# Performance work log

Hardware: AMD Instinct MI355X
Metric: run time of the kernel (lower is better)

## Reference

```python
"""Interleaved hybrid streaming-encoder trunk (chunk-causal, CHUNK = 64 frames).

Layer i uses token mixer (i mod 2): 0 -> S5 diagonal complex state-space layer,
1 -> RetNet multi-scale retention in its chunkwise-recurrent form. Every layer is
followed by a dense SwiGLU FFN. Pre-RMSNorm before every sub-layer, plain residual
adds, one final RMSNorm.

Inputs : x (BATCH, SEQ, D_MODEL) float32 plus per-layer parameters (stacked over
         the layers that use them).
Output : (BATCH, SEQ, D_MODEL).
"""
import math
import jax, jax.numpy as jnp
from jax import lax


D_MODEL = 1024
BATCH = 4
SEQ = 8192
DEPTH = 2

CHUNK = 64
N_MIXERS = 2
N_S5_LAYERS = (DEPTH + 1) // 2
N_RET_LAYERS = DEPTH // 2

S5_GROUP = 16
S5_GROUPS = D_MODEL // S5_GROUP
S5_STATE = 64
S5_DT_MIN = 1e-3
S5_DT_MAX = 1e-1

RET_QK_DIM = 256
RET_HEADS = D_MODEL // RET_QK_DIM
RET_V_DIM = 2 * RET_QK_DIM
RET_QK_WIDTH = RET_HEADS * RET_QK_DIM
RET_V_WIDTH = RET_HEADS * RET_V_DIM
RET_PROJ_WIDTH = 2 * RET_QK_WIDTH + 2 * RET_V_WIDTH
ROPE_BASE = 10000.0

FFN_HIDDEN = -(-8 * D_MODEL // (3 * 256)) * 256
NORM_EPS = 1e-6


def rmsnorm(x, g):
    xf = x.astype(jnp.float32)
    y = xf * lax.rsqrt(jnp.mean(jnp.square(xf), axis=-1, keepdims=True) + NORM_EPS)
    return (y * g.astype(jnp.float32)).astype(x.dtype)


def swiglu(u, w_gate, w_up, w_down):
    h = jax.nn.silu(u @ w_gate.astype(u.dtype)) * (u @ w_up.astype(u.dtype))
    return h @ w_down.astype(u.dtype)


def _linear_recurrence_combine(e1, e2):
    a1, b1 = e1
    a2, b2 = e2
    return a1 * a2, a2 * b1 + b2


def s5_mixer(u, lam_re, lam_im, log_step, b_re, b_im, c_re, c_im, d, glu_w, glu_b):
    f32 = jnp.float32
    bsz, seq, _ = u.shape
    uf = u.astype(f32).reshape(bsz, seq, S5_GROUPS, S5_GROUP)
    lam = lax.complex(lam_re.astype(f32), lam_im.astype(f32))
    step = jnp.exp(log_step.astype(f32))[:, None]
    lam_bar = jnp.exp(lam * step)
    b = lax.complex(b_re.astype(f32), b_im.astype(f32))
    b_bar = ((lam_bar - 1.0) / lam)[..., None] * b
    bu = jnp.einsum('blgn,gpn->blgp', uf.astype(jnp.complex64), b_bar)
    a = jnp.broadcast_to(lam_bar, (1, seq, S5_GROUPS, S5_STATE))
    _, states = lax.associative_scan(_linear_recurrence_combine, (a, bu), axis=1)
    c = lax.complex(c_re.astype(f32), c_im.astype(f32))
    y = jnp.einsum('gnp,blgp->blgn', c, states).real + d.astype(f32) * uf
    y = jax.nn.gelu(y.reshape(bsz, seq, D_MODEL))
    y = y * jax.nn.sigmoid(y @ glu_w.astype(f32) + glu_b.astype(f32))
    return y.astype(u.dtype)


def _rotary_tables(seq):
    inv_freq = 1.0 / (ROPE_BASE ** jnp.linspace(0.0, 1.0, RET_QK_DIM // 2, dtype=jnp.float32))
    ang = jnp.arange(seq, dtype=jnp.float32)[:, None] * inv_freq[None, :]
    return jnp.cos(ang)[None, :, None, :], jnp.sin(ang)[None, :, None, :]


def _apply_rotary(t, cos, sin):
    t1, t2 = jnp.split(t, 2, axis=-1)
    return jnp.concatenate([t1 * cos - t2 * sin, t1 * sin + t2 * cos], axis=-1)


def retention_mixer(u, w_qkvg, gn_w, w_o):
    f32 = jnp.float32
    bsz, seq, _ = u.shape
    n_chunks = seq // CHUNK
    proj = jnp.matmul(u, w_qkvg.astype(u.dtype)).astype(f32)
    q, k, v, g = jnp.split(proj, [RET_QK_WIDTH, 2 * RET_QK_WIDTH, 2 * RET_QK_WIDTH + RET_V_WIDTH], axis=-1)
    q = q.reshape(bsz, seq, RET_HEADS, RET_QK_DIM)
    k = k.reshape(bsz, seq, RET_HEADS, RET_QK_DIM) * (RET_QK_DIM ** -0.5)
    v = v.reshape(bsz, seq, RET_HEADS, RET_V_DIM)
    cos, sin = _rotary_tables(seq)
    q = _apply_rotary(q, cos, sin)
    k = _apply_rotary(k, cos, sin)

    log_gamma = jnp.log1p(-jnp.exp2(-5.0 - jnp.arange(RET_HEADS, dtype=f32)))
    pos = jnp.arange(CHUNK, dtype=f32)
    intra_decay = jnp.exp(log_gamma[:, None, None] * jnp.abs(pos[:, None] - pos[None, :]))
    q_decay = jnp.exp((pos[:, None] + 1.0) * log_gamma[None, :])
    k_decay = jnp.exp((CHUNK - 1.0 - pos)[:, None] * log_gamma[None, :])
    chunk_decay = jnp.exp(CHUNK * log_gamma)

    def to_chunks(t):
        return t.reshape(bsz, n_chunks, CHUNK, RET_HEADS, t.shape[-1]).swapaxes(0, 1)

    def step(state, qkv):
        qc, kc, vc = qkv
        scores = jnp.einsum('bihd,bjhd->bhij', qc, kc) * intra_decay
        o_intra = jnp.einsum('bhij,bjhe->bihe', scores, vc)
        o_cross = jnp.einsum('bihd,bhde->bihe', qc * q_decay[None, :, :, None], state)
        new_state = state * chunk_decay[None, :, None, None] + jnp.einsum(
            'bjhd,bjhe->bhde', kc * k_decay[None, :, :, None], vc)
        return new_state, o_intra + o_cross

    state0 = jnp.zeros((bsz, RET_HEADS, RET_QK_DIM, RET_V_DIM), f32)
    _, o = lax.scan(step, state0, (to_chunks(q), to_chunks(k), to_chunks(v)))
    o = o.swapaxes(0, 1).reshape(bsz, seq, RET_HEADS, RET_V_DIM)
    mean = jnp.mean(o, axis=-1, keepdims=True)
    var = jnp.mean(jnp.square(o - mean), axis=-1, keepdims=True)
    o = ((o - mean) * lax.rsqrt(var + NORM_EPS)).reshape(bsz, seq, RET_V_WIDTH) * gn_w.astype(f32)
    y = jax.nn.silu(g) * o
    return jnp.matmul(y.astype(u.dtype), w_o.astype(u.dtype))


def setup_inputs(seed: int = 0) -> dict:
    key = jax.random.key(seed)
    ks = jax.random.split(key, 24)
    f32 = jnp.float32
    nrm = lambda k, s, sc: jax.random.normal(k, s, f32) * sc
    x = jax.random.normal(ks[0], (BATCH, SEQ, D_MODEL), f32)

    s5_norm = 1.0 + nrm(ks[1], (N_S5_LAYERS, D_MODEL), 0.02)
    s5_lambda_re = -0.5 + nrm(ks[2], (N_S5_LAYERS, S5_GROUPS, S5_STATE), 0.01)
    s5_lambda_im = (math.pi * jnp.arange(S5_STATE, dtype=f32))[None, None, :] + nrm(
        ks[3], (N_S5_LAYERS, S5_GROUPS, S5_STATE), 0.01)
    s5_log_step = jax.random.uniform(ks[4], (N_S5_LAYERS, S5_GROUPS), f32,
                                     math.log(S5_DT_MIN), math.log(S5_DT_MAX))
    b_scale = (2.0 * S5_GROUP) ** -0.5
    s5_b_re = nrm(ks[5], (N_S5_LAYERS, S5_GROUPS, S5_STATE, S5_GROUP), b_scale)
    s5_b_im = nrm(ks[6], (N_S5_LAYERS, S5_GROUPS, S5_STATE, S5_GROUP), b_scale)
    c_scale = S5_STATE ** -0.5
    s5_c_re = nrm(ks[7], (N_S5_LAYERS, S5_GROUPS, S5_GROUP, S5_STATE), c_scale)
    s5_c_im = nrm(ks[8], (N_S5_LAYERS, S5_GROUPS, S5_GROUP, S5_STATE), c_scale)
    s5_d = nrm(ks[9], (N_S5_LAYERS, S5_GROUPS, S5_GROUP), 1.0)
    s5_glu_w = nrm(ks[10], (N_S5_LAYERS, D_MODEL, D_MODEL), D_MODEL ** -0.5)
    s5_glu_b = nrm(ks[11], (N_S5_LAYERS, D_MODEL), 0.01)

    ret_norm = 1.0 + nrm(ks[12], (N_RET_LAYERS, D_MODEL), 0.02)
    ret_w_qkvg = nrm(ks[13], (N_RET_LAYERS, D_MODEL, RET_PROJ_WIDTH), D_MODEL ** -0.5)
    ret_gn_w = 1.0 + nrm(ks[14], (N_RET_LAYERS, RET_V_WIDTH), 0.02)
    ret_w_o = nrm(ks[15], (N_RET_LAYERS, RET_V_WIDTH, D_MODEL), RET_V_WIDTH ** -0.5)

    ffn_norm = 1.0 + nrm(ks[16], (DEPTH, D_MODEL), 0.02)
    ffn_w_gate = nrm(ks[17], (DEPTH, D_MODEL, FFN_HIDDEN), D_MODEL ** -0.5)
    ffn_w_up = nrm(ks[18], (DEPTH, D_MODEL, FFN_HIDDEN), D_MODEL ** -0.5)
    ffn_w_down = nrm(ks[19], (DEPTH, FFN_HIDDEN, D_MODEL), FFN_HIDDEN ** -0.5)
    final_norm = 1.0 + nrm(ks[20], (D_MODEL,), 0.02)
    return {'x': x, 's5_norm': s5_norm, 's5_lambda_re': s5_lambda_re, 's5_lambda_im': s5_lambda_im,
            's5_log_step': s5_log_step, 's5_b_re': s5_b_re, 's5_b_im': s5_b_im,
            's5_c_re': s5_c_re, 's5_c_im': s5_c_im, 's5_d': s5_d,
            's5_glu_w': s5_glu_w, 's5_glu_b': s5_glu_b,
            'ret_norm': ret_norm, 'ret_w_qkvg': ret_w_qkvg, 'ret_gn_w': ret_gn_w, 'ret_w_o': ret_w_o,
            'ffn_norm': ffn_norm, 'ffn_w_gate': ffn_w_gate, 'ffn_w_up': ffn_w_up,
            'ffn_w_down': ffn_w_down, 'final_norm': final_norm}


def reference(x, s5_norm, s5_lambda_re, s5_lambda_im, s5_log_step, s5_b_re, s5_b_im,
              s5_c_re, s5_c_im, s5_d, s5_glu_w, s5_glu_b,
              ret_norm, ret_w_qkvg, ret_gn_w, ret_w_o,
              ffn_norm, ffn_w_gate, ffn_w_up, ffn_w_down, final_norm):
    for i in range(DEPTH):
        j = i // N_MIXERS
        if i % N_MIXERS == 0:
            x = x + s5_mixer(rmsnorm(x, s5_norm[j]), s5_lambda_re[j], s5_lambda_im[j],
                             s5_log_step[j], s5_b_re[j], s5_b_im[j], s5_c_re[j], s5_c_im[j],
                             s5_d[j], s5_glu_w[j], s5_glu_b[j])
        else:
            x = x + retention_mixer(rmsnorm(x, ret_norm[j]), ret_w_qkvg[j], ret_gn_w[j], ret_w_o[j])
        x = x + swiglu(rmsnorm(x, ffn_norm[i]), ffn_w_gate[i], ffn_w_up[i], ffn_w_down[i])
    return rmsnorm(x, final_norm)
```

## Files before the change

kernel.hip:

```cpp
#include <hip/hip_runtime.h>
#include <hip/hip_cooperative_groups.h>
#include <cstdio>
#include <cstdint>
#define MK_MODE 3
#define LAS __attribute__((address_space(3)))
#define GAS __attribute__((address_space(1)))
namespace mk {
typedef unsigned short bf16;
typedef short bf16x8 __attribute__((ext_vector_type(8)));
typedef short s16x4 __attribute__((ext_vector_type(4)));
typedef float f32x4 __attribute__((ext_vector_type(4)));
typedef unsigned u32x4 __attribute__((ext_vector_type(4)));
typedef unsigned u32x2 __attribute__((ext_vector_type(2)));
typedef __bf16 bf2_t __attribute__((ext_vector_type(2)));
typedef float f2_t __attribute__((ext_vector_type(2)));

constexpr int T = 32768, D = 1024, L = 8192, FF = 2816, PW = 6144, NWAVES = 8, NTHREADS = 512;
constexpr float EPS = 1e-6f;
constexpr float LOG2_ROPE = 13.287712379549449f;

constexpr size_t MiB = (size_t)1 << 20;
constexpr size_t WS_CTL = 0;
constexpr size_t WS_SSQ = 1 * MiB;
constexpr size_t WS_WGLU = 8 * MiB;
// ... 79 lines not shown
    asm volatile("s_waitcnt vmcnt(0)" ::: "memory");
    __syncthreads();
    if (threadIdx.x == 0) {
        unsigned* bar = b.bar;
        __builtin_amdgcn_s_waitcnt(0);
        unsigned nloc = b.st[0], nx = b.st[1];
        if (nloc == 0u) { xcd_barrier_complete(bar, b.x, nloc, nx); b.st[0] = nloc; b.st[1] = nx; }
        const unsigned old = xb_add(&bar[XB_XSUB(b.x)], 1u);
        const unsigned gen = old / nloc;
        if (old + 1u == (gen + 1u) * nloc) {
            __builtin_amdgcn_fence(__ATOMIC_RELEASE, "agent");
            asm volatile("s_waitcnt vmcnt(0)" ::: "memory");
            const unsigned og = xb_add(&bar[XB_TOP], 1u);
            const unsigned tg = og / nx;
            if (og + 1u == (tg + 1u) * nx) xb_add(&bar[XB_TOPGEN], 1u);
            else XB_SPIN(xb_ld(&bar[XB_TOPGEN]) == tg, bar);
            __builtin_amdgcn_fence(__ATOMIC_ACQUIRE, "agent");
            xb_add(&bar[XB_XGEN(b.x)], 1u);
            asm volatile("s_waitcnt vmcnt(0)" ::: "memory");
        } else {
            XB_SPIN(xb_ld(&bar[XB_XGEN(b.x)]) == gen, bar);
            __builtin_amdgcn_fence(__ATOMIC_ACQUIRE, "agent");
            asm volatile("s_waitcnt vmcnt(0)" ::: "memory");
        }
    }
    __syncthreads();
}
}
namespace pg8 {
#define PG8_LAS __attribute__((address_space(3)))
typedef unsigned short bf16_t;
typedef short bf16x8 __attribute__((ext_vector_type(8)));
typedef float f32x4 __attribute__((ext_vector_type(4)));
typedef unsigned u32x4 __attribute__((ext_vector_type(4)));
constexpr int BM = 256, BK = 64, HALF = 128, HTB = HALF * BK * 2  , STAGE_BYTES = 8 * HTB, NXCD = 8, WGM = 8;

__host__ __device__ __forceinline__ int lds_byte(int r, int c) { const int st = (r >> 4) * 2 + (c >> 5), rr = r & 15, cc = c & 31, ob = rr * 64 + cc * 2; return st * 1024 + (ob ^ (((ob >> 9) & 1) << 5)); }
__host__ __device__ __forceinline__ void stage_rc(int b, int& R, int& C) { const int st = b / 1024, sb = b % 1024, swz = sb ^ (((sb >> 9) & 1) << 5); R = (st >> 1) * 16 + swz / 64; C = (st & 1) * 32 + (swz % 64) / 2; }
__host__ __device__ __forceinline__ int perm32(int rho) { const int n = rho >> 4, i = rho & 15; return 8 * (i >> 2) + 4 * n + (i & 3); }

struct Unit { int pm, pn; };
struct Gemm { const bf16_t* A; const bf16_t* Bt; int M, N, K; };

struct StaticOrder {
    int nM, nN, nwg, G, c;
    __host__ __device__ void init(int M, int N, int G_, int c_) { nM = M / BM; nN = N / BM; nwg = nM * nN; G = G_; c = c_; }
    __host__ __device__ bool next(int i, Unit& u) const {
        const long L = (long)i * G + c; if (L >= nwg) return false;
        int wgid = (int)L; { const int q = nwg / NXCD, r = nwg % NXCD, xcd = wgid % NXCD, off = wgid / NXCD; wgid = (xcd < r ? xcd * (q + 1) : r * (q + 1) + (xcd - r) * q) + off; }
        const int nig = WGM * nN, gid = wgid / nig, fm = gid * WGM, gsz = (nM - fm) < WGM ? (nM - fm) : WGM;
        u.pm = fm + ((wgid % nig) % gsz); u.pn = (wgid % nig) / gsz; return true;
    }
    __device__ __forceinline__ void a_ready(const Unit&) const {}
    __device__ __forceinline__ void done(const Unit&) const {}
};

__device__ __forceinline__ unsigned cvt_pk_bf16(float lo, float hi) { unsigned r; asm volatile("v_cvt_pk_bf16_f32 %0, %1, %2" : "=v"(r) : "v"(lo), "v"(hi)); return r; }
typedef float f32x2 __attribute__((ext_vector_type(2)));
template <class Epi, class Sched, bool ALIGN_EPI = false, bool SP2 = false>
__device__ __forceinline__ void gemm_phase(PG8_LAS unsigned char* lds, const Gemm g, const Sched& S, const Epi& E) {
    const int tid = threadIdx.x, wid = __builtin_amdgcn_readfirstlane(tid >> 6), lane = tid & 63, wr = wid >> 2, wc = wid & 3, fr = lane & 15, fq = lane >> 4;
    const int K = g.K, nt = K / BK;
    unsigned voffA[2], voffB[2];
#pragma unroll
    for (int i = 0; i < 2; ++i) { int R, C; stage_rc(tid * 16 + i * 8192, R, C); const int Rb = Epi::PERM ? ((R & ~31) + perm32(R & 31)) : R;
        voffA[i] = (unsigned)(R * K + C) * 2u; voffB[i] = (unsigned)(Rb * K + C) * 2u; }
    const size_t kstep = (size_t)(BK * 2);
    const size_t hstep = (size_t)HALF * K * 2;
    const size_t tstep = 2 * hstep;
    const unsigned ldsw = (unsigned)wid * 1024u;
    const int aoff = lds_byte(wr * 64 + fr, fq * 8), boff = lds_byte(wc * 32 + fr, fq * 8);
#define PG8_SA(b, h) (((b) * 2 + (h)) * HTB)
#define PG8_SB(b, h) ((4 + (b) * 2 + (h)) * HTB)
#define PG8_STAGE(bufoff, gbase, voff) do { _Pragma("unroll") for (int _i = 0; _i < 2; ++_i) \
        __builtin_amdgcn_global_load_lds((const unsigned*)((const char*)(gbase) + (voff)[_i]), (PG8_LAS unsigned*)(lds + (bufoff) + ldsw + _i * 8192), 16, 0, 0); } while (0)
#define PG8_LDA(dst, b, h) do { _Pragma("unroll") for (int m = 0; m < 4; ++m) _Pragma("unroll") for (int k = 0; k < 2; ++k) dst[m][k] = *(const PG8_LAS bf16x8*)(lds + PG8_SA(b, h) + aoff + m * 2048 + k * 1024); } while (0)
#define PG8_LDB(dst, b, h) do { _Pragma("unroll") for (int n = 0; n < 2; ++n) _Pragma("unroll") for (int k = 0; k < 2; ++k) dst[n][k] = *(const PG8_LAS bf16x8*)(lds + PG8_SB(b, h) + boff + n * 2048 + k * 1024); } while (0)
#define PG8_MMA(ai, bj, At, Bt) do { __builtin_amdgcn_s_setprio(1); _Pragma("unroll") for (int m = 0; m < 4; ++m) _Pragma("unroll") for (int n = 0; n < 2; ++n) _Pragma("unroll") for (int k = 0; k < 2; ++k) \
        acc[ai][bj][m][n] = __builtin_amdgcn_mfma_f32_16x16x32_bf16(Bt[n][k], At[m][k], acc[ai][bj][m][n], 0, 0, 0); __builtin_amdgcn_s_setprio(0); } while (0)
#define PG8_WAIT_V(n) asm volatile("s_waitcnt vmcnt(" #n ")" ::: "memory")
#define PG8_WAIT_L(n) asm volatile("s_waitcnt lgkmcnt(" #n ")" ::: "memory")
#define PG8_BAR __builtin_amdgcn_s_barrier()
#define PG8_SCHED __builtin_amdgcn_sched_barrier(0)
    Unit cur, nxt; int ui = 0;
    if (!S.next(0, cur)) return;
    f32x4 acc[2][2][4][2];
#pragma unroll
    for (int a = 0; a < 2; ++a)
#pragma unroll
        for (int b = 0; b < 2; ++b)
#pragma unroll
            for (int m = 0; m < 4; ++m)
#pragma unroll
                for (int n = 0; n < 2; ++n) acc[a][b][m][n] = (f32x4){0.f, 0.f, 0.f, 0.f};
    bf16x8 At[4][2], B0[2][2], B1[2][2];
    const char* cA = (const char*)g.A + (size_t)cur.pm * tstep; const char* cB = (const char*)g.Bt + (size_t)cur.pn * tstep;
    S.a_ready(cur);
    if constexpr (SP2) {
        PG8_STAGE(PG8_SB(0, 0), cB, voffB); PG8_STAGE(PG8_SB(0, 1), cB + hstep, voffB); PG8_STAGE(PG8_SA(0, 0), cA, voffA); PG8_STAGE(PG8_SA(0, 1), cA + hstep, voffA);
        if (wr == 1) PG8_BAR;
        PG8_WAIT_V(2); PG8_BAR;
        PG8_STAGE(PG8_SB(1, 0), cB + kstep, voffB); PG8_STAGE(PG8_SA(1, 0), cA + kstep, voffA); PG8_STAGE(PG8_SB(1, 1), cB + hstep + kstep, voffB);
        PG8_WAIT_V(6); PG8_BAR;
    } else {
        PG8_STAGE(PG8_SB(0, 0), cB, voffB); PG8_STAGE(PG8_SA(0, 0), cA, voffA); PG8_STAGE(PG8_SB(0, 1), cB + hstep, voffB); PG8_STAGE(PG8_SA(0, 1), cA + hstep, voffA);
        if (wr == 1) PG8_BAR;
        PG8_WAIT_V(4); PG8_BAR;
        PG8_STAGE(PG8_SB(1, 0), cB + kstep, voffB); PG8_STAGE(PG8_SA(1, 0), cA + kstep, voffA); PG8_STAGE(PG8_SB(1, 1), cB + hstep + kstep, voffB);
        PG8_WAIT_V(6); PG8_BAR;
    }
    for (;;) {
        const bool has_next = S.next(ui + 1, nxt);
        const char* nA = has_next ? (const char*)g.A + (size_t)nxt.pm * tstep : cA; const char* nB = has_next ? (const char*)g.Bt + (size_t)nxt.pn * tstep : cB;
        for (int t = 0; t < nt; t += 2) {
            const bool last = (t == nt - 2);
            const char* a1 = cA + (size_t)(t + 1) * kstep;
            const char* a2 = last ? nA : cA + (size_t)(t + 2) * kstep; const char* b2 = last ? nB : cB + (size_t)(t + 2) * kstep;
            const char* a3 = a2 + kstep; const char* b3 = b2 + kstep;
            if (last && has_next) S.a_ready(nxt);
            if constexpr (SP2) {
            PG8_LDB(B0, 0, 0); PG8_LDB(B1, 0, 1); PG8_SCHED; PG8_LDA(At, 0, 0); PG8_STAGE(PG8_SA(1, 1), a1 + hstep, voffA);
            PG8_WAIT_V(8); PG8_WAIT_L(0); PG8_BAR; PG8_MMA(0, 0, At, B0); PG8_MMA(0, 1, At, B1); PG8_BAR; PG8_SCHED;
            PG8_LDA(At, 0, 1); PG8_STAGE(PG8_SB(0, 0), b2, voffB); PG8_STAGE(PG8_SB(0, 1), b2 + hstep, voffB); PG8_STAGE(PG8_SA(0, 0), a2, voffA);
            PG8_WAIT_V(8); PG8_WAIT_L(0); PG8_BAR; PG8_MMA(1, 0, At, B0); PG8_MMA(1, 1, At, B1); PG8_BAR; PG8_SCHED;
            PG8_LDB(B0, 1, 0); PG8_LDB(B1, 1, 1); PG8_SCHED; PG8_LDA(At, 1, 0); PG8_STAGE(PG8_SA(0, 1), a2 + hstep, voffA);
            PG8_WAIT_V(8); PG8_WAIT_L(0); PG8_BAR; PG8_MMA(0, 0, At, B0); PG8_MMA(0, 1, At, B1); PG8_BAR; PG8_SCHED;
            PG8_LDA(At, 1, 1); PG8_STAGE(PG8_SB(1, 0), b3, voffB); PG8_STAGE(PG8_SB(1, 1), b3 + hstep, voffB); PG8_STAGE(PG8_SA(1, 0), a3, voffA);
            PG8_WAIT_V(8); PG8_WAIT_L(0); PG8_BAR; PG8_MMA(1, 0, At, B0); PG8_MMA(1, 1, At, B1); PG8_BAR; PG8_SCHED;
            } else {
            PG8_LDB(B0, 0, 0); PG8_SCHED; PG8_LDA(At, 0, 0); PG8_STAGE(PG8_SA(1, 1), a1 + hstep, voffA);
            PG8_WAIT_L(8); PG8_BAR; PG8_WAIT_L(0); PG8_MMA(0, 0, At, B0); PG8_BAR; PG8_SCHED;
            PG8_LDB(B1, 0, 1); PG8_STAGE(PG8_SB(0, 0), b2, voffB);
            PG8_BAR; PG8_WAIT_L(0); PG8_MMA(0, 1, At, B1); PG8_BAR;
            PG8_LDA(At, 0, 1); PG8_STAGE(PG8_SA(0, 0), a2, voffA);
            PG8_BAR; PG8_WAIT_L(0); PG8_MMA(1, 0, At, B0); PG8_BAR; PG8_SCHED;
            PG8_STAGE(PG8_SB(0, 1), b2 + hstep, voffB);
            PG8_WAIT_V(6); PG8_BAR; PG8_MMA(1, 1, At, B1); PG8_BAR;
            PG8_LDB(B0, 1, 0); PG8_SCHED; PG8_LDA(At, 1, 0); PG8_STAGE(PG8_SA(0, 1), a2 + hstep, voffA);
            PG8_WAIT_L(8); PG8_BAR; PG8_WAIT_L(0); PG8_MMA(0, 0, At, B0); PG8_BAR; PG8_SCHED;
            PG8_LDB(B1, 1, 1); PG8_STAGE(PG8_SB(1, 0), b3, voffB);
            PG8_BAR; PG8_WAIT_L(0); PG8_MMA(0, 1, At, B1); PG8_BAR;
            PG8_LDA(At, 1, 1); PG8_STAGE(PG8_SA(1, 0), a3, voffA);
            PG8_BAR; PG8_WAIT_L(0); PG8_MMA(1, 0, At, B0); PG8_BAR; PG8_SCHED;
            PG8_STAGE(PG8_SB(1, 1), b3 + hstep, voffB);
            PG8_WAIT_V(6); PG8_BAR; PG8_MMA(1, 1, At, B1); PG8_BAR;
            }
        }
        if constexpr (ALIGN_EPI) { if (wr == 0) PG8_BAR; }
        if constexpr (!Epi::AFTER_DRAIN) { E(acc, cur, wr, wc, fr, fq); S.done(cur); }
        if (!has_next) break;
#pragma unroll
        for (int a = 0; a < 2; ++a)
#pragma unroll
            for (int b = 0; b < 2; ++b)
#pragma unroll
                for (int m = 0; m < 4; ++m)
#pragma unroll
                    for (int n = 0; n < 2; ++n) acc[a][b][m][n] = (f32x4){0.f, 0.f, 0.f, 0.f};
        cur = nxt; cA = nA; cB = nB; ++ui;
        if constexpr (ALIGN_EPI) { if (wr == 1) PG8_BAR; }
    }
    PG8_WAIT_V(0);
    if constexpr (!ALIGN_EPI) { if (wr == 0) PG8_BAR; }
    PG8_BAR;
    if constexpr (Epi::AFTER_DRAIN) { E.fused(acc, cur, wr, wc, fr, fq, lds, wid, lane); S.done(cur); }
#undef PG8_SA
#undef PG8_SB
#undef PG8_STAGE
#undef PG8_LDA
#undef PG8_LDB
#undef PG8_MMA
#undef PG8_WAIT_V
#undef PG8_WAIT_L
#undef PG8_BAR
#undef PG8_SCHED
}
}
namespace pg8 {
using mk::pk2; using mk::bf_lo; using mk::bf_hi;
__device__ __forceinline__ float row_rstd(const float* part, int r, int fq) {
    const f32x4 v = *(const f32x4*)(part + (size_t)r * 16 + 4 * fq);
    float s = (v[0] + v[1]) + (v[2] + v[3]);
    s += __shfl_xor(s, 16); s += __shfl_xor(s, 32);
    return rsqrtf(s * (1.0f / 1024.0f) + mk::EPS);
}
template <bool GLU> struct EpiResid {
    static constexpr bool PERM = true, AFTER_DRAIN = false;
    const float* xin; bf16_t* xb; float* part; const bf16_t* Yg; const float* bias;
    __device__ __forceinline__ void operator()(const f32x4 (&acc)[2][2][4][2], const Unit& u, int wr, int wc, int fr, int fq) const {
        const int row0 = u.pm * BM + wr * 64 + fr, colb = u.pn * BM + wc * 32 + 8 * fq;
#pragma unroll
        for (int ai = 0; ai < 2; ++ai)
#pragma unroll
            for (int m = 0; m < 4; ++m) {
                const int r = row0 + ai * HALF + m * 16; float ss = 0.f;
#pragma unroll
                for (int bj = 0; bj < 2; ++bj) {
                    const size_t off = (size_t)r * 1024 + colb + bj * HALF;
                    f32x4 v0 = acc[ai][bj][m][0], v1 = acc[ai][bj][m][1], x0, x1;
                    if (GLU) {
                        const f32x4 b0 = *(const f32x4*)(bias + colb + bj * HALF), b1 = *(const f32x4*)(bias + colb + bj * HALF + 4);
                        const u32x4 y = *(const u32x4*)(Yg + off);
                        v0[0] = bf_lo(y[0]) * mk::fast_sigmoid(v0[0] + b0[0]); v0[1] = bf_hi(y[0]) * mk::fast_sigmoid(v0[1] + b0[1]);
                        v0[2] = bf_lo(y[1]) * mk::fast_sigmoid(v0[2] + b0[2]); v0[3] = bf_hi(y[1]) * mk::fast_sigmoid(v0[3] + b0[3]);
                        v1[0] = bf_lo(y[2]) * mk::fast_sigmoid(v1[0] + b1[0]); v1[1] = bf_hi(y[2]) * mk::fast_sigmoid(v1[1] + b1[1]);
                        v1[2] = bf_lo(y[3]) * mk::fast_sigmoid(v1[2] + b1[2]); v1[3] = bf_hi(y[3]) * mk::fast_sigmoid(v1[3] + b1[3]);
                        x0 = *(const f32x4*)(xin + off); x1 = *(const f32x4*)(xin + off + 4);
                    } else {
                        const u32x4 xv = *(const u32x4*)(xb + off);
                        x0 = (f32x4){bf_lo(xv[0]), bf_hi(xv[0]), bf_lo(xv[1]), bf_hi(xv[1])}; x1 = (f32x4){bf_lo(xv[2]), bf_hi(xv[2]), bf_lo(xv[3]), bf_hi(xv[3])};
                    }
                    const f32x4 o0 = x0 + v0, o1 = x1 + v1;
                    u32x4 w; w.x = pk2(o0[0], o0[1]); w.y = pk2(o0[2], o0[3]); w.z = pk2(o1[0], o1[1]); w.w = pk2(o1[2], o1[3]);
                    *(u32x4*)(xb + off) = w;
                    ss += (o0[0] * o0[0] + o0[1] * o0[1]) + (o0[2] * o0[2] + o0[3] * o0[3]) + (o1[0] * o1[0] + o1[1] * o1[1]) + (o1[2] * o1[2] + o1[3] * o1[3]);
                }
                ss += __shfl_xor(ss, 16); ss += __shfl_xor(ss, 32);
                if (fq == 0) part[(size_t)r * 16 + u.pn * 4 + wc] = ss;
            }
    }
};
struct EpiGateUp {
    static constexpr bool PERM = true, AFTER_DRAIN = false;
    bf16_t* H; const float* part;
    __device__ __forceinline__ void operator()(const f32x4 (&acc)[2][2][4][2], const Unit& u, int wr, int wc, int fr, int fq) const {
        const int row0 = u.pm * BM + wr * 64 + fr, col = u.pn * HALF + wc * 32 + 8 * fq;
#pragma unroll
        for (int ai = 0; ai < 2; ++ai)
#pragma unroll
            for (int m = 0; m < 4; ++m) {
                const int r = row0 + ai * HALF + m * 16; const float rs = row_rstd(part, r, fq);
                float h[8];
#pragma unroll
                for (int n = 0; n < 2; ++n)
#pragma unroll
                    for (int j = 0; j < 4; ++j) h[4 * n + j] = mk::fast_silu(acc[ai][0][m][n][j] * rs) * (acc[ai][1][m][n][j] * rs);
                u32x4 w; w.x = pk2(h[0], h[1]); w.y = pk2(h[2], h[3]); w.z = pk2(h[4], h[5]); w.w = pk2(h[6], h[7]);
                *(u32x4*)(H + (size_t)r * mk::FF + col) = w;
            }
    }
};
struct EpiProj {
    static constexpr bool PERM = true, AFTER_DRAIN = false;
    bf16_t *Q, *K, *VD, *SG; const float* part;
    __device__ __forceinline__ void operator()(const f32x4 (&acc)[2][2][4][2], const Unit& u, int wr, int wc, int fr, int fq) const {
        const int row0 = u.pm * BM + wr * 64 + fr, cin = wc * 32 + 8 * fq;
        if (u.pn < 8) {
            const int h = u.pn & 3; bf16_t* dst = (u.pn < 4 ? Q : K) + h * 256 + cin; const float sc0 = u.pn < 4 ? 1.0f : 0.0625f;
            float invf[8];
#pragma unroll
            for (int j = 0; j < 8; ++j) invf[j] = exp2f(-((float)(cin + j) * (1.0f / 127.0f)) * mk::LOG2_ROPE);
#pragma unroll
            for (int ai = 0; ai < 2; ++ai)
#pragma unroll
                for (int m = 0; m < 4; ++m) {
                    const int r = row0 + ai * HALF + m * 16; const float sc = row_rstd(part, r, fq) * sc0, pos = (float)(r & (mk::L - 1));
                    float o1[8], o2[8];
#pragma unroll
                    for (int n = 0; n < 2; ++n)
#pragma unroll
                        for (int j = 0; j < 4; ++j) { float sn, cs; mk::sincos_rev(pos * invf[4 * n + j], sn, cs);
                            const float t1 = acc[ai][0][m][n][j] * sc, t2 = acc[ai][1][m][n][j] * sc;
                            o1[4 * n + j] = t1 * cs - t2 * sn; o2[4 * n + j] = t1 * sn + t2 * cs; }
                    u32x4 w1, w2; w1.x = pk2(o1[0], o1[1]); w1.y = pk2(o1[2], o1[3]); w1.z = pk2(o1[4], o1[5]); w1.w = pk2(o1[6], o1[7]);
                    w2.x = pk2(o2[0], o2[1]); w2.y = pk2(o2[2], o2[3]); w2.z = pk2(o2[4], o2[5]); w2.w = pk2(o2[6], o2[7]);
                    *(u32x4*)(dst + (size_t)r * 1024) = w1; *(u32x4*)(dst + (size_t)r * 1024 + 128) = w2;
                }
        } else {
            const bool isv = u.pn < 16; const int ct = isv ? u.pn - 8 : u.pn - 16;
            bf16_t* dst = (isv ? VD : SG) + ct * 256 + cin; const float lg = mk::log2_gamma(ct >> 1);
#pragma unroll
            for (int ai = 0; ai < 2; ++ai)
#pragma unroll
                for (int m = 0; m < 4; ++m) {
                    const int r = row0 + ai * HALF + m * 16; const float rs = row_rstd(part, r, fq);
                    const float vs = rs * exp2f(lg * (float)(63 - (r & 63)));
#pragma unroll
                    for (int bj = 0; bj < 2; ++bj) {
                        float o[8];
#pragma unroll
                        for (int n = 0; n < 2; ++n)
#pragma unroll
                            for (int j = 0; j < 4; ++j) { const float a = acc[ai][bj][m][n][j]; o[4 * n + j] = isv ? a * vs : mk::fast_silu(a * rs); }
                        u32x4 w; w.x = pk2(o[0], o[1]); w.y = pk2(o[2], o[3]); w.z = pk2(o[4], o[5]); w.w = pk2(o[6], o[7]);
                        *(u32x4*)(dst + (size_t)r * 2048 + bj * HALF) = w;
                    }
                }
        }
    }
};
}
namespace mk {
#define MFMA16(a, b, c) __builtin_amdgcn_mfma_f32_16x16x32_bf16((a), (b), (c), 0, 0, 0)
#define LDS_WAIT() asm volatile("s_waitcnt lgkmcnt(0)" ::: "memory")

struct Frame {
    LAS unsigned char* lds;
    int tid, lane, wave, G;
    const float* const* in; float* out; unsigned char* ws;
    bf16* pp;
};

__device__ __forceinline__ void transpose_item(const float* W, int K, int N, const float* gain, bf16* WT, int mode, int item, LAS float* scr, int lane) {
    const int nblk = N / 32, kb = item / nblk, nb = item % nblk, k0 = 64 * kb, n0 = 32 * nb;
    f32x4 v[8];
#pragma unroll
    for (int i = 0; i < 8; ++i) v[i] = *(const f32x4*)(W + (size_t)(k0 + (lane >> 3) + 8 * i) * N + n0 + 4 * (lane & 7));
#pragma unroll
    for (int i = 0; i < 8; ++i) { const int kk = (lane >> 3) + 8 * i; const float gs = gain ? gain[k0 + kk] : 1.0f; LAS float* d = scr + kk * 33 + 4 * (lane & 7);
        d[0] = v[i][0] * gs; d[1] = v[i][1] * gs; d[2] = v[i][2] * gs; d[3] = v[i][3] * gs; }
    LDS_WAIT(); asm volatile("" ::: "memory");
    const int c = lane & 7;
    const int r0 = (mode == 0) ? n0 : ((n0 >> 7) * 256 + (mode == 2 ? 128 : 0) + (n0 & 127));
#pragma unroll
    for (int j = 0; j < 4; ++j) { const int n = (lane >> 3) + 8 * j; const LAS float* s = scr + (8 * c) * 33 + n;
        u32x4 o; o.x = pk2(s[0 * 33], s[1 * 33]); o.y = pk2(s[2 * 33], s[3 * 33]); o.z = pk2(s[4 * 33], s[5 * 33]); o.w = pk2(s[6 * 33], s[7 * 33]);
        *(u32x4*)(WT + (size_t)(r0 + n) * K + k0 + 8 * c) = o; }
    LDS_WAIT(); asm volatile("" ::: "memory");
}
__device__ __forceinline__ void p0_weights(Frame& F) {
    LAS float* scr = (LAS float*)(F.lds + F.wave * 8448);
    const int gw = blockIdx.x * NWAVES + F.wave, NGW = F.G * NWAVES;
    constexpr int I_GLU = 16 * 32, I_GU = 16 * 88, I_DN = 44 * 32, I_QK = 16 * 192, I_WO = 32 * 32;
    constexpr int NITEMS = I_GLU + 2 * (2 * I_GU + I_DN) + I_QK + I_WO;
    unsigned char* ws = F.ws;
    for (int it = gw; it < NITEMS; it += NGW) {
        int r = it;
        if (r < I_GLU) { transpose_item(F.in[10], D, D, nullptr, (bf16*)(ws + WS_WGLU), 0, r, scr, F.lane); continue; } r -= I_GLU;
        bool done = false;
#pragma unroll
        for (int l = 0; l < 2; ++l) {
            if (done) break;
            bf16* gu = (bf16*)(ws + (l ? WS_WGU1 : WS_WGU0)); bf16* dn = (bf16*)(ws + (l ? WS_WDN1 : WS_WDN0));
            if (r < I_GU) { transpose_item(F.in[17] + (size_t)l * D * FF, D, FF, F.in[16] + l * D, gu, 1, r, scr, F.lane); done = true; break; } r -= I_GU;
            if (r < I_GU) { transpose_item(F.in[18] + (size_t)l * D * FF, D, FF, F.in[16] + l * D, gu, 2, r, scr, F.lane); done = true; break; } r -= I_GU;
            if (r < I_DN) { transpose_item(F.in[19] + (size_t)l * FF * D, FF, D, nullptr, dn, 0, r, scr, F.lane); done = true; break; } r -= I_DN;
        }
        if (done) continue;
        if (r < I_QK) { transpose_item(F.in[13], D, PW, F.in[12], (bf16*)(ws + WS_WQKVG), 0, r, scr, F.lane); continue; } r -= I_QK;
        transpose_item(F.in[15], 2048, D, nullptr, (bf16*)(ws + WS_WO), 0, r, scr, F.lane);
    }
}

__device__ __forceinline__ void p0_s5consts(Frame& F) {
    LAS float* ap = (LAS float*)(F.lds + 70000 - 70000 % 16);
    LAS float* bb = ap + 17 * 64 * 2;
    LAS float* cc = bb + 64 * 16 * 2;
    for (int item = blockIdx.x; item < 256; item += F.G) {
        const int g = item >> 2, part = item & 3, tid = F.tid;
        __syncthreads();
        if (tid < 64) {
            const int p = tid; const float lr = F.in[2][g * 64 + p], li = F.in[3][g * 64 + p], dt = expf(F.in[4][g]);
#pragma unroll 1
            for (int l = 0; l <= 16; ++l) { const float er = expf(lr * dt * (float)l); float sn, cs; sincos_rev(li * dt * (float)l, sn, cs); ap[(l * 64 + p) * 2] = er * cs; ap[(l * 64 + p) * 2 + 1] = er * sn; }
            const float er = expf(lr * dt); float sn, cs; sincos_rev(li * dt, sn, cs);
            const float ar = er * cs, ai = er * sn, nr = ar - 1.0f, ni = ai, den = lr * lr + li * li;
            const float fr = (nr * lr + ni * li) / den, fi = (ni * lr - nr * li) / den;
#pragma unroll 1
// ... 249 lines not shown
              _Pragma("unroll") for (int mt = 0; mt < 4; ++mt) S[mt] = S[mt] * cd; \
              S[0] = MFMA16(cat8(k0, k1), vt, S[0]); S[1] = MFMA16(cat8(k2, k3), vt, S[1]); S[2] = MFMA16(cat8(k4, k5), vt, S[2]); S[3] = MFMA16(cat8(k6, k7), vt, S[3]); } \
            { s16x4 k0, k1, k2, k3, k4, k5, k6, k7; \
              TR8(k0, k1, k2, k3, k4, k5, k6, k7, ka, 32 * 528, 36 * 528, 32 * 528 + 32, 36 * 528 + 32, 32 * 528 + 64, 36 * 528 + 64, 32 * 528 + 96, 36 * 528 + 96); \
              const bf16x8 vt = dh ? vt11 : vt01; \
              S[0] = MFMA16(cat8(k0, k1), vt, S[0]); S[1] = MFMA16(cat8(k2, k3), vt, S[1]); S[2] = MFMA16(cat8(k4, k5), vt, S[2]); S[3] = MFMA16(cat8(k6, k7), vt, S[3]); } \
        } while (0)
#pragma unroll 1
        for (int c2 = 0; c2 < 128; c2 += 2) { P7_STEP(c2, RA); P7_STEP(c2 + 1, RB); }
#undef P7_STEP
        __syncthreads();
        if (dh == 0) {
            LAS unsigned char* OBp = F.lds + OB_OFF + (127 & 1) * OBB;
            const f32x4 b0 = *(const LAS f32x4*)(OBp + ((it * 2 + 0) * 64 + lane) * 16), b1 = *(const LAS f32x4*)(OBp + ((it * 2 + 1) * 64 + lane) * 16);
            const f32x4 o0 = (ap0 + b0) * rowscale, o1 = (ap1 + b1) * rowscale;
            u32x2 w0, w1; w0.x = pk2(o0[0], o0[1]); w0.y = pk2(o0[2], o0[3]); w1.x = pk2(o1[0], o1[1]); w1.y = pk2(o1[2], o1[3]);
            bf16* op = C.Vp + (size_t)(127 * 64 + 16 * it + lr) * 2048 + 4 * lg;
            if (!probe) { *(u32x2*)op = w0; *(u32x2*)(op + 16) = w1; } else asm volatile("" :: "v"(w0.x), "v"(w0.y), "v"(w1.x), "v"(w1.y));
        }
        __syncthreads();
    }
}


__device__ __forceinline__ void p8_gn(Frame& F, bool probe) {
    const int gw = blockIdx.x * NWAVES + F.wave, NGW = F.G * NWAVES, lane = F.lane;
    const bf16* O = (const bf16*)(F.ws + WS_VD); bf16* SG = (bf16*)(F.ws + WS_SG); const float* gnw = F.in[14];
    for (int item = gw; item < T * 4; item += NGW) {
        const size_t off = (size_t)item * 512 + 8 * lane; const int hcol = (item & 3) * 512 + 8 * lane;
        const u32x4 ov = *(const u32x4*)(O + off), gv = *(const u32x4*)(SG + off);
        float o[8] = {bf_lo(ov.x), bf_hi(ov.x), bf_lo(ov.y), bf_hi(ov.y), bf_lo(ov.z), bf_hi(ov.z), bf_lo(ov.w), bf_hi(ov.w)};
        float sg[8] = {bf_lo(gv.x), bf_hi(gv.x), bf_lo(gv.y), bf_hi(gv.y), bf_lo(gv.z), bf_hi(gv.z), bf_lo(gv.w), bf_hi(gv.w)};
        float s = 0.f;
#pragma unroll
        for (int j = 0; j < 8; ++j) s += o[j];
        const float mean = wave_sum(s) * (1.0f / 512.0f); float q = 0.f;
#pragma unroll
        for (int j = 0; j < 8; ++j) { o[j] -= mean; q += o[j] * o[j]; }
        const float rs = rsqrtf(wave_sum(q) * (1.0f / 512.0f) + EPS);
        const f32x4 w0 = *(const f32x4*)(gnw + hcol), w1 = *(const f32x4*)(gnw + hcol + 4);
        float y[8];
#pragma unroll
        for (int j = 0; j < 8; ++j) y[j] = sg[j] * o[j] * rs * (j < 4 ? w0[j] : w1[j - 4]);
        u32x4 wv; wv.x = pk2(y[0], y[1]); wv.y = pk2(y[2], y[3]); wv.z = pk2(y[4], y[5]); wv.w = pk2(y[6], y[7]);
        if (!probe) *(u32x4*)(SG + off) = wv; else asm volatile("" :: "v"(wv.x), "v"(wv.y), "v"(wv.z), "v"(wv.w));
    }
}
}
namespace mk {
namespace cg = cooperative_groups;
enum { PH_PREP = 0, PH_S5 = 1, PH_GLU = 2, PH_GU0 = 3, PH_DN0 = 4, PH_PROJ = 5, PH_SCORE = 6, PH_REC = 7, PH_GN = 8, PH_WO = 9, PH_GU1 = 10, PH_DN1 = 11, PH_FINAL = 12, PH_ADAPT = 13 };
struct Args { const float* in[21]; float* out; unsigned char* ws; unsigned mask; unsigned flags; };

__global__ void __launch_bounds__(NTHREADS, 2) mk_fwd(Args a) {
    extern __shared__ __attribute__((aligned(16))) unsigned char lds_raw[];
    cg::grid_group grid = cg::this_grid();
    Frame F;
    F.lds = (LAS unsigned char*)lds_raw; F.tid = threadIdx.x; F.lane = F.tid & 63; F.wave = __builtin_amdgcn_readfirstlane(F.tid >> 6); F.G = gridDim.x;
    F.in = a.in; F.out = a.out; F.ws = a.ws; F.pp = (a.flags & 1u) ? (bf16*)(a.ws + 304 * MiB) : (bf16*)a.out;
    unsigned char* ws = a.ws; const unsigned mask = a.mask; const bool probe = (a.flags & 1u) != 0u;
    float* RX = probe ? (float*)(ws + 304 * MiB) : a.out; bf16* RXB = probe ? (bf16*)(ws + 432 * MiB) : (bf16*)(ws + WS_XB); float* RSSQ = probe ? (float*)(ws + 496 * MiB) : (float*)(ws + WS_SSQ);
    volatile LAS unsigned* MISC = (volatile LAS unsigned*)(F.lds + LDS_BYTES - 256);
    if (F.tid < 64) MISC[F.tid] = 0u;
    __syncthreads();
    XcdBarrier bar = xcd_barrier_post((unsigned*)(ws + WS_CTL) + 1024, MISC + 8);
    bool dirty = false; int nseam = 0;
#define SEAM() do { if (dirty) { if (nseam == 0) grid.sync(); else xcd_barrier(bar); ++nseam; } dirty = true; } while (0)
#define ON(p) (mask & (1u << (p)))
    bf16* XB = (bf16*)(ws + WS_XB); float* SSQ = (float*)(ws + WS_SSQ);
    typedef pg8::StaticOrder SO;

    if (ON(PH_PREP) || ON(PH_ADAPT)) {
        SEAM();
        if (ON(PH_PREP)) { if (!(a.flags & 2u)) p0_weights(F); if (!(a.flags & 4u)) p0_s5consts(F); if (!(a.flags & 8u)) rows_to_u(F, a.in[0], a.in[1], (bf16*)(ws + WS_U)); }
    }
    if (ON(PH_S5)) { SEAM(); p1_s5(F); }
    if (ON(PH_GLU)) { SEAM();
        pg8::Gemm g{(const bf16*)(ws + WS_YG), (const bf16*)(ws + WS_WGLU), T, D, D}; SO S; S.init(T, D, F.G, (int)blockIdx.x);
        pg8::EpiResid<true> E{a.in[0], RXB, RSSQ, (const bf16*)(ws + WS_YG), a.in[11]};
        pg8::gemm_phase<pg8::EpiResid<true>, SO, true, true>(F.lds, g, S, E); }
#define FFN_PHASES(l) do { \
        if (ON(l ? PH_GU1 : PH_GU0)) { SEAM(); \
            pg8::Gemm g{XB, (const bf16*)(ws + (l ? WS_WGU1 : WS_WGU0)), T, 2 * FF, D}; SO S; S.init(T, 2 * FF, F.G, (int)blockIdx.x); \
            pg8::EpiGateUp E{(bf16*)(ws + WS_H), SSQ}; \
            pg8::gemm_phase<pg8::EpiGateUp, SO, true, true>(F.lds, g, S, E); } \
        if (ON(l ? PH_DN1 : PH_DN0)) { SEAM(); \
            pg8::Gemm g{(const bf16*)(ws + WS_H), (const bf16*)(ws + (l ? WS_WDN1 : WS_WDN0)), T, D, FF}; SO S; S.init(T, D, F.G, (int)blockIdx.x); \
            pg8::EpiResid<false> E{nullptr, RXB, RSSQ, nullptr, nullptr}; \
            pg8::gemm_phase<pg8::EpiResid<false>, SO, true, true>(F.lds, g, S, E); } } while (0)
    FFN_PHASES(0);
    if (ON(PH_PROJ)) { SEAM();
        pg8::Gemm g{XB, (const bf16*)(ws + WS_WQKVG), T, PW, D}; SO S; S.init(T, PW, F.G, (int)blockIdx.x);
        pg8::EpiProj E{(bf16*)(ws + WS_Q), (bf16*)(ws + WS_K), (bf16*)(ws + WS_VD), (bf16*)(ws + WS_SG), SSQ};
        pg8::gemm_phase<pg8::EpiProj, SO, true, true>(F.lds, g, S, E); }
    if (ON(PH_SCORE)) { SEAM(); p6_scores(F); }
    if (ON(PH_REC)) { SEAM(); p7_ret(F, probe); }
    if (ON(PH_GN)) { SEAM(); p8_gn(F, probe); }
    if (ON(PH_WO)) { SEAM();
        pg8::Gemm g{(const bf16*)(ws + WS_SG), (const bf16*)(ws + WS_WO), T, D, 2048}; SO S; S.init(T, D, F.G, (int)blockIdx.x);
        pg8::EpiResid<false> E{nullptr, RXB, RSSQ, nullptr, nullptr};
        pg8::gemm_phase<pg8::EpiResid<false>, SO, true, true>(F.lds, g, S, E); }
    FFN_PHASES(1);
#undef FFN_PHASES
    if (ON(PH_FINAL)) { SEAM(); rows_final(F, XB, a.in[20], RX); }
#undef SEAM
#undef ON
}

static int g_grid = 0;
inline void launch(void* const* d_in, void* d_out, void* d_ws, unsigned mask, hipStream_t stream, unsigned flags = 0) {
    if (g_grid == 0) {
        int dev = 0, cus = 0, per_cu = 0;
        hipGetDevice(&dev); hipDeviceGetAttribute(&cus, hipDeviceAttributeMultiprocessorCount, dev);
        hipFuncSetAttribute((const void*)mk_fwd, hipFuncAttributeMaxDynamicSharedMemorySize, LDS_BYTES);
        hipOccupancyMaxActiveBlocksPerMultiprocessor(&per_cu, (const void*)mk_fwd, NTHREADS, LDS_BYTES);
        if (per_cu < 1) { fprintf(stderr, "mk_fwd: occupancy query says %d blocks per CU\n", per_cu); per_cu = 1; }
        g_grid = cus;
        (void)hipGetLastError();
    }
    (void)hipMemsetAsync(d_ws, 0, 65536, stream);
    Args a{};
    for (int i = 0; i < 21; ++i) a.in[i] = (const float*)d_in[i];
    a.out = (float*)d_out; a.ws = (unsigned char*)d_ws; a.mask = mask; a.flags = flags;
    void* args[] = {&a};
    hipError_t e = hipLaunchCooperativeKernel((const void*)mk_fwd, dim3(g_grid), dim3(NTHREADS), args, LDS_BYTES, stream);
    if (e != hipSuccess) fprintf(stderr, "mk_fwd: cooperative launch failed: %s (grid %d)\n", hipGetErrorString(e), g_grid);
}
}
#ifndef MK_MODE
#define MK_MODE 1
#endif
#define BIT(p) (1u << (mk::p))
extern "C" void kernel_launch(void* const* d_in, const int* in_sizes, int n_in, void* d_out, int out_size, void* d_ws, size_t ws_size, hipStream_t stream) {
    const float* x = (const float*)d_in[0]; float* out = (float*)d_out; char* ws = (char*)d_ws;
#if MK_MODE == 1
    nv::s5_sublayer(d_in, x, out, ws, stream);
    mk::launch(d_in, d_out, d_ws, BIT(PH_ADAPT) | BIT(PH_PREP) | BIT(PH_GU0) | BIT(PH_DN0), stream);
    nv::ret_sublayer(d_in, out, ws, stream);
    mk::launch(d_in, d_out, d_ws, BIT(PH_ADAPT) | BIT(PH_PREP) | BIT(PH_GU1) | BIT(PH_DN1) | BIT(PH_FINAL), stream);
#elif MK_MODE == 2
    mk::launch(d_in, d_out, d_ws, BIT(PH_PREP) | BIT(PH_S5) | BIT(PH_GLU) | BIT(PH_GU0) | BIT(PH_DN0), stream);
    nv::ret_sublayer(d_in, out, ws, stream);
    mk::launch(d_in, d_out, d_ws, BIT(PH_ADAPT) | BIT(PH_PREP) | BIT(PH_GU1) | BIT(PH_DN1) | BIT(PH_FINAL), stream);
#else
    mk::launch(d_in, d_out, d_ws, 0x1fffu, stream);
#ifdef PROBE_MASK
#ifndef PROBE_FLAGS
#define PROBE_FLAGS 0u
#endif
    for (int r = 0; r < PROBE_REP; ++r) mk::launch(d_in, d_out, d_ws, PROBE_MASK, stream, 1u | PROBE_FLAGS);
#endif
#endif
}
```

Measured before the change: 2.234 ms.

## Prefetch row RMS partials into LDS during GEMM mainloop; batch residual epilogue loads

The gate-up and projection epilogues now get their per-row RMSNorm partial sums from LDS. A few K-steps before the end of each tile, those partials are loaded from global memory into registers and summed, then written to LDS on the last step, so each lane no longer does a global load plus shuffles per row inside the epilogue. The residual epilogue also loads the bias once per tile and issues the x/Yg loads for several rows together before computing, so memory latency is overlapped. The gate-up epilogue gains debug skip flags tied to a.flags bits, and the change uses extra LDS beyond STAGE_BYTES, which adds register and LDS pressure.

```diff
diff --git a/kernel.hip b/kernel.hip
--- a/kernel.hip
+++ b/kernel.hip
@@ -185,7 +185,7 @@
 #define PG8_WAIT_L(n) asm volatile("s_waitcnt lgkmcnt(" #n ")" ::: "memory")
 #define PG8_BAR __builtin_amdgcn_s_barrier()
 #define PG8_SCHED __builtin_amdgcn_sched_barrier(0)
-    Unit cur, nxt; int ui = 0;
+    Unit cur, nxt; int ui = 0; typename Epi::Pf pf;
     if (!S.next(0, cur)) return;
     f32x4 acc[2][2][4][2];
 #pragma unroll
@@ -221,6 +221,8 @@
             const char* a2 = last ? nA : cA + (size_t)(t + 2) * kstep; const char* b2 = last ? nB : cB + (size_t)(t + 2) * kstep;
             const char* a3 = a2 + kstep; const char* b3 = b2 + kstep;
             if (last && has_next) S.a_ready(nxt);
+            if (t == (nt >= 4 ? nt - 4 : 0)) E.pf_issue(cur, tid, pf);
+            if (last) E.pf_commit(pf, tid, lds + STAGE_BYTES);
             if constexpr (SP2) {
             PG8_LDB(B0, 0, 0); PG8_LDB(B1, 0, 1); PG8_SCHED; PG8_LDA(At, 0, 0); PG8_STAGE(PG8_SA(1, 1), a1 + hstep, voffA);
             PG8_WAIT_V(8); PG8_WAIT_L(0); PG8_BAR; PG8_MMA(0, 0, At, B0); PG8_MMA(0, 1, At, B1); PG8_BAR; PG8_SCHED;
@@ -287,67 +289,119 @@
     s += __shfl_xor(s, 16); s += __shfl_xor(s, 32);
     return rsqrtf(s * (1.0f / 1024.0f) + mk::EPS);
 }
+struct PfNone {};
 template <bool GLU> struct EpiResid {
     static constexpr bool PERM = true, AFTER_DRAIN = false;
+    typedef PfNone Pf;
+    __device__ __forceinline__ void pf_issue(const Unit&, int, Pf&) const {}
+    __device__ __forceinline__ void pf_commit(const Pf&, int, PG8_LAS unsigned char*) const {}
     const float* xin; bf16_t* xb; float* part; const bf16_t* Yg; const float* bias;
     __device__ __forceinline__ void operator()(const f32x4 (&acc)[2][2][4][2], const Unit& u, int wr, int wc, int fr, int fq) const {
         const int row0 = u.pm * BM + wr * 64 + fr, colb = u.pn * BM + wc * 32 + 8 * fq;
+        f32x4 bv[2][2];
+        if (GLU) {
+#pragma unroll
+            for (int bj = 0; bj < 2; ++bj) { bv[bj][0] = *(const f32x4*)(bias + colb + bj * HALF); bv[bj][1] = *(const f32x4*)(bias + colb + bj * HALF + 4); }
+        }
+        constexpr int MB = GLU ? 2 : 4;
 #pragma unroll
         for (int ai = 0; ai < 2; ++ai)
 #pragma unroll
-            for (int m = 0; m < 4; ++m) {
-                const int r = row0 + ai * HALF + m * 16; float ss = 0.f;
-#pragma unroll
-                for (int bj = 0; bj < 2; ++bj) {
-                    const size_t off = (size_t)r * 1024 + colb + bj * HALF;
-                    f32x4 v0 = acc[ai][bj][m][0], v1 = acc[ai][bj][m][1], x0, x1;
-                    if (GLU) {
-                        const f32x4 b0 = *(const f32x4*)(bias + colb + bj * HALF), b1 = *(const f32x4*)(bias + colb + bj * HALF + 4);
-                        const u32x4 y = *(const u32x4*)(Yg + off);
-                        v0[0] = bf_lo(y[0]) * mk::fast_sigmoid(v0[0] + b0[0]); v0[1] = bf_hi(y[0]) * mk::fast_sigmoid(v0[1] + b0[1]);
-                        v0[2] = bf_lo(y[1]) * mk::fast_sigmoid(v0[2] + b0[2]); v0[3] = bf_hi(y[1]) * mk::fast_sigmoid(v0[3] + b0[3]);
-                        v1[0] = bf_lo(y[2]) * mk::fast_sigmoid(v1[0] + b1[0]); v1[1] = bf_hi(y[2]) * mk::fast_sigmoid(v1[1] + b1[1]);
-                        v1[2] = bf_lo(y[3]) * mk::fast_sigmoid(v1[2] + b1[2]); v1[3] = bf_hi(y[3]) * mk::fast_sigmoid(v1[3] + b1[3]);
-                        x0 = *(const f32x4*)(xin + off); x1 = *(const f32x4*)(xin + off + 4);
-                    } else {
-                        const u32x4 xv = *(const u32x4*)(xb + off);
-                        x0 = (f32x4){bf_lo(xv[0]), bf_hi(xv[0]), bf_lo(xv[1]), bf_hi(xv[1])}; x1 = (f32x4){bf_lo(xv[2]), bf_hi(xv[2]), bf_lo(xv[3]), bf_hi(xv[3])};
+            for (int mb = 0; mb < 4; mb += MB) {
+                f32x4 x0[MB][2], x1[MB][2]; u32x4 yv[MB][2];
+#pragma unroll
+                for (int mm = 0; mm < MB; ++mm)
+#pragma unroll
+                    for (int bj = 0; bj < 2; ++bj) {
+                        const size_t off = (size_t)(row0 + ai * HALF + (mb + mm) * 16) * 1024 + colb + bj * HALF;
+                        if (GLU) { x0[mm][bj] = *(const f32x4*)(xin + off); x1[mm][bj] = *(const f32x4*)(xin + off + 4); yv[mm][bj] = *(const u32x4*)(Yg + off); }
+                        else { yv[mm][bj] = *(const u32x4*)(xb + off); }
                     }
-                    const f32x4 o0 = x0 + v0, o1 = x1 + v1;
-                    u32x4 w; w.x = pk2(o0[0], o0[1]); w.y = pk2(o0[2], o0[3]); w.z = pk2(o1[0], o1[1]); w.w = pk2(o1[2], o1[3]);
-                    *(u32x4*)(xb + off) = w;
-                    ss += (o0[0] * o0[0] + o0[1] * o0[1]) + (o0[2] * o0[2] + o0[3] * o0[3]) + (o1[0] * o1[0] + o1[1] * o1[1]) + (o1[2] * o1[2] + o1[3] * o1[3]);
+                asm volatile("" ::: "memory");
+#pragma unroll
+                for (int mm = 0; mm < MB; ++mm) {
+                    const int m = mb + mm, r = row0 + ai * HALF + m * 16; float ss = 0.f;
+#pragma unroll
+                    for (int bj = 0; bj < 2; ++bj) {
+                        const size_t off = (size_t)r * 1024 + colb + bj * HALF;
+                        f32x4 v0 = acc[ai][bj][m][0], v1 = acc[ai][bj][m][1], xa, xc; const u32x4 y = yv[mm][bj];
+                        if (GLU) {
+                            const f32x4 b0 = bv[bj][0], b1 = bv[bj][1];
+                            v0[0] = bf_lo(y[0]) * mk::fast_sigmoid(v0[0] + b0[0]); v0[1] = bf_hi(y[0]) * mk::fast_sigmoid(v0[1] + b0[1]);
+                            v0[2] = bf_lo(y[1]) * mk::fast_sigmoid(v0[2] + b0[2]); v0[3] = bf_hi(y[1]) * mk::fast_sigmoid(v0[3] + b0[3]);
+                            v1[0] = bf_lo(y[2]) * mk::fast_sigmoid(v1[0] + b1[0]); v1[1] = bf_hi(y[2]) * mk::fast_sigmoid(v1[1] + b1[1]);
+                            v1[2] = bf_lo(y[3]) * mk::fast_sigmoid(v1[2] + b1[2]); v1[3] = bf_hi(y[3]) * mk::fast_sigmoid(v1[3] + b1[3]);
+                            xa = x0[mm][bj]; xc = x1[mm][bj];
+                        } else {
+                            xa = (f32x4){bf_lo(y[0]), bf_hi(y[0]), bf_lo(y[1]), bf_hi(y[1])}; xc = (f32x4){bf_lo(y[2]), bf_hi(y[2]), bf_lo(y[3]), bf_hi(y[3])};
+                        }
+                        const f32x4 o0 = xa + v0, o1 = xc + v1;
+                        u32x4 w; w.x = pk2(o0[0], o0[1]); w.y = pk2(o0[2], o0[3]); w.z = pk2(o1[0], o1[1]); w.w = pk2(o1[2], o1[3]);
+                        *(u32x4*)(xb + off) = w;
+                        ss += (o0[0] * o0[0] + o0[1] * o0[1]) + (o0[2] * o0[2] + o0[3] * o0[3]) + (o1[0] * o1[0] + o1[1] * o1[1]) + (o1[2] * o1[2] + o1[3] * o1[3]);
+                    }
+                    ss += __shfl_xor(ss, 16); ss += __shfl_xor(ss, 32);
+                    if (fq == 0) part[(size_t)r * 16 + u.pn * 4 + wc] = ss;
                 }
-                ss += __shfl_xor(ss, 16); ss += __shfl_xor(ss, 32);
-                if (fq == 0) part[(size_t)r * 16 + u.pn * 4 + wc] = ss;
             }
     }
 };
+struct PfRow { f32x4 a, b; };
+struct RowScalePf {
+    const float* part;
+    __device__ __forceinline__ void issue(const Unit& u, int tid, PfRow& pf) const { const float* p = part + (size_t)(u.pm * BM + (tid & 255)) * 16 + 8 * (tid >> 8); pf.a = *(const f32x4*)p; pf.b = *(const f32x4*)(p + 4); }
+    __device__ __forceinline__ void commit(const PfRow& pf, int tid, PG8_LAS unsigned char* ldsx) const { ((PG8_LAS float*)ldsx)[tid] = ((pf.a[0] + pf.a[1]) + (pf.a[2] + pf.a[3])) + ((pf.b[0] + pf.b[1]) + (pf.b[2] + pf.b[3])); }
+};
+__device__ __forceinline__ void tile_rstd(const PG8_LAS unsigned char* ldsx, int wr, int fr, float (&rs)[2][4]) {
+    const PG8_LAS float* ps = (const PG8_LAS float*)ldsx;
+#pragma unroll
+    for (int ai = 0; ai < 2; ++ai)
+#pragma unroll
+        for (int m = 0; m < 4; ++m) { const int t = ai * HALF + wr * 64 + m * 16 + fr; rs[ai][m] = rsqrtf((ps[t] + ps[256 + t]) * (1.0f / 1024.0f) + mk::EPS); }
+}
 struct EpiGateUp {
     static constexpr bool PERM = true, AFTER_DRAIN = false;
-    bf16_t* H; const float* part;
+    typedef PfRow Pf;
+    bf16_t* H; const float* part; unsigned skip; const PG8_LAS unsigned char* ldsx;
+    __device__ __forceinline__ void pf_issue(const Unit& u, int tid, Pf& pf) const { RowScalePf{part}.issue(u, tid, pf); }
+    __device__ __forceinline__ void pf_commit(const Pf& pf, int tid, PG8_LAS unsigned char* lx) const { RowScalePf{part}.commit(pf, tid, lx); }
     __device__ __forceinline__ void operator()(const f32x4 (&acc)[2][2][4][2], const Unit& u, int wr, int wc, int fr, int fq) const {
+        if (skip & 16u) { asm volatile("" :: "v"(acc[0][0][0][0][0]), "v"(acc[1][1][3][1][3])); return; }
         const int row0 = u.pm * BM + wr * 64 + fr, col = u.pn * HALF + wc * 32 + 8 * fq;
+        float rsv[2][4]; tile_rstd(ldsx, wr, fr, rsv);
+        if (skip & 64u) {
+#pragma unroll
+            for (int ai = 0; ai < 2; ++ai)
+#pragma unroll
+                for (int m = 0; m < 4; ++m) { const int r = row0 + ai * HALF + m * 16;
+                    u32x4 w; w.x = pk2(acc[ai][0][m][0][0], acc[ai][0][m][0][1]); w.y = pk2(acc[ai][0][m][0][2], acc[ai][0][m][0][3]); w.z = pk2(acc[ai][1][m][1][0], acc[ai][1][m][1][1]); w.w = pk2(acc[ai][1][m][1][2], rsv[ai][m]);
+                    *(u32x4*)(H + (size_t)r * mk::FF + col) = w; }
+            return; }
 #pragma unroll
         for (int ai = 0; ai < 2; ++ai)
 #pragma unroll
             for (int m = 0; m < 4; ++m) {
-                const int r = row0 + ai * HALF + m * 16; const float rs = row_rstd(part, r, fq);
+                const int r = row0 + ai * HALF + m * 16; const float rs = rsv[ai][m];
                 float h[8];
 #pragma unroll
                 for (int n = 0; n < 2; ++n)
 #pragma unroll
                     for (int j = 0; j < 4; ++j) h[4 * n + j] = mk::fast_silu(acc[ai][0][m][n][j] * rs) * (acc[ai][1][m][n][j] * rs);
                 u32x4 w; w.x = pk2(h[0], h[1]); w.y = pk2(h[2], h[3]); w.z = pk2(h[4], h[5]); w.w = pk2(h[6], h[7]);
+                if (skip & 32u) asm volatile("" :: "v"(w.x), "v"(w.y), "v"(w.z), "v"(w.w)); else
                 *(u32x4*)(H + (size_t)r * mk::FF + col) = w;
             }
     }
 };
 struct EpiProj {
     static constexpr bool PERM = true, AFTER_DRAIN = false;
-    bf16_t *Q, *K, *VD, *SG; const float* part;
+    typedef PfRow Pf;
+    bf16_t *Q, *K, *VD, *SG; const float* part; const PG8_LAS unsigned char* ldsx;
+    __device__ __forceinline__ void pf_issue(const Unit& u, int tid, Pf& pf) const { RowScalePf{part}.issue(u, tid, pf); }
+    __device__ __forceinline__ void pf_commit(const Pf& pf, int tid, PG8_LAS unsigned char* lx) const { RowScalePf{part}.commit(pf, tid, lx); }
     __device__ __forceinline__ void operator()(const f32x4 (&acc)[2][2][4][2], const Unit& u, int wr, int wc, int fr, int fq) const {
         const int row0 = u.pm * BM + wr * 64 + fr, cin = wc * 32 + 8 * fq;
+        float rsv[2][4]; tile_rstd(ldsx, wr, fr, rsv);
         if (u.pn < 8) {
             const int h = u.pn & 3; bf16_t* dst = (u.pn < 4 ? Q : K) + h * 256 + cin; const float sc0 = u.pn < 4 ? 1.0f : 0.0625f;
             float invf[8];
@@ -357,7 +411,7 @@
             for (int ai = 0; ai < 2; ++ai)
 #pragma unroll
                 for (int m = 0; m < 4; ++m) {
-                    const int r = row0 + ai * HALF + m * 16; const float sc = row_rstd(part, r, fq) * sc0, pos = (float)(r & (mk::L - 1));
+                    const int r = row0 + ai * HALF + m * 16; const float sc = rsv[ai][m] * sc0, pos = (float)(r & (mk::L - 1));
                     float o1[8], o2[8];
 #pragma unroll
                     for (int n = 0; n < 2; ++n)
@@ -376,7 +430,7 @@
             for (int ai = 0; ai < 2; ++ai)
 #pragma unroll
                 for (int m = 0; m < 4; ++m) {
-                    const int r = row0 + ai * HALF + m * 16; const float rs = row_rstd(part, r, fq);
+                    const int r = row0 + ai * HALF + m * 16; const float rs = rsv[ai][m];
                     const float vs = rs * exp2f(lg * (float)(63 - (r & 63)));
 #pragma unroll
                     for (int bj = 0; bj < 2; ++bj) {
@@ -792,7 +846,7 @@
 #define FFN_PHASES(l) do { \
         if (ON(l ? PH_GU1 : PH_GU0)) { SEAM(); \
             pg8::Gemm g{XB, (const bf16*)(ws + (l ? WS_WGU1 : WS_WGU0)), T, 2 * FF, D}; SO S; S.init(T, 2 * FF, F.G, (int)blockIdx.x); \
-            pg8::EpiGateUp E{(bf16*)(ws + WS_H), SSQ}; \
+            pg8::EpiGateUp E{(bf16*)(ws + WS_H), SSQ, a.flags & 0x70u, F.lds + pg8::STAGE_BYTES}; \
             pg8::gemm_phase<pg8::EpiGateUp, SO, true, true>(F.lds, g, S, E); } \
         if (ON(l ? PH_DN1 : PH_DN0)) { SEAM(); \
             pg8::Gemm g{(const bf16*)(ws + WS_H), (const bf16*)(ws + (l ? WS_WDN1 : WS_WDN0)), T, D, FF}; SO S; S.init(T, D, F.G, (int)blockIdx.x); \
@@ -801,7 +855,7 @@
     FFN_PHASES(0);
     if (ON(PH_PROJ)) { SEAM();
         pg8::Gemm g{XB, (const bf16*)(ws + WS_WQKVG), T, PW, D}; SO S; S.init(T, PW, F.G, (int)blockIdx.x);
-        pg8::EpiProj E{(bf16*)(ws + WS_Q), (bf16*)(ws + WS_K), (bf16*)(ws + WS_VD), (bf16*)(ws + WS_SG), SSQ};
+        pg8::EpiProj E{(bf16*)(ws + WS_Q), (bf16*)(ws + WS_K), (bf16*)(ws + WS_VD), (bf16*)(ws + WS_SG), SSQ, F.lds + pg8::STAGE_BYTES};
         pg8::gemm_phase<pg8::EpiProj, SO, true, true>(F.lds, g, S, E); }
     if (ON(PH_SCORE)) { SEAM(); p6_scores(F); }
     if (ON(PH_REC)) { SEAM(); p7_ret(F, probe); }
```

Result: faster. 2.174 ms (-2.7%).
